# Kernel tuning notes

Hardware: AMD Instinct MI355X
Metric: run time of the kernel (lower is better)

The kernel has to match this reference:

```python
import jax, jax.numpy as jnp
from jax import lax
import numpy as np

D_MODEL = 1024
BATCH = 8
SEQ = 4096
DEPTH = 4

GRID_W = 64
CTX_LEN = 256
D_MIX = D_MODEL
CONV_W = D_MIX // 4
CONV_GROUPS = 4
CONV_K = 31
GLA_W = D_MIX // 4
GLA_HEADS = 4
GLA_DV = GLA_W // GLA_HEADS
GLA_DK = GLA_DV // 2
GLA_RANK = 16
GLA_GATE_NORM = 16.0
GLA_CHUNK = 64
ATT_W = D_MIX - CONV_W - GLA_W
HEAD_DIM = 64
N_HEADS = ATT_W // HEAD_DIM
N_KV_HEADS = 2
Q_BLOCK = 128
ROPE_BASE = 10000.0
ROT_FREQS = HEAD_DIM // 4
D_FF = 2816
N_MOD = 9
EPS = 1e-6
IN_SIZES = (CONV_W, CONV_W, GLA_HEADS * GLA_DK, GLA_HEADS * GLA_DK, GLA_W, GLA_W,
            GLA_RANK, GLA_RANK, ATT_W, N_KV_HEADS * HEAD_DIM, N_KV_HEADS * HEAD_DIM)
IN_WIDTH = sum(IN_SIZES)


def rms_norm(x, g):
    xf = x.astype(jnp.float32)
    y = xf * lax.rsqrt(jnp.mean(xf * xf, axis=-1, keepdims=True) + EPS)
    return (y * g.astype(jnp.float32)).astype(x.dtype)


def pre(x, mod, j, g):
    return rms_norm(x, g) * (1 + mod[:, :, 3 * j + 1]) + mod[:, :, 3 * j]


def half_ffn(x, mod, j, g, w1, w2):
    gu = pre(x, mod, j, g) @ w1
    a, u = jnp.split(gu, 2, axis=-1)
    return x + 0.5 * mod[:, :, 3 * j + 2] * ((jax.nn.silu(a) * u) @ w2)


def split_proj(p):
    idx = np.cumsum(np.array(IN_SIZES))[:-1].tolist()
    return jnp.split(p, idx, axis=-1)


def conv_module(a, gate, w_dw, b_dw, g, b):
    h = a * jax.nn.sigmoid(gate)
    h = lax.conv_general_dilated(h, w_dw[:, None, :].astype(h.dtype), window_strides=(1,),
                                 padding=[(CONV_K // 2, CONV_K // 2)],
                                 dimension_numbers=('NWC', 'WIO', 'NWC'),
                                 feature_group_count=CONV_W) + b_dw
    B, T, C = h.shape
    hf = h.astype(jnp.float32).reshape(B, T, CONV_GROUPS, C // CONV_GROUPS)
    mu = jnp.mean(hf, axis=-1, keepdims=True)
    var = jnp.mean(jnp.square(hf - mu), axis=-1, keepdims=True)
    hf = ((hf - mu) * lax.rsqrt(var + EPS)).reshape(B, T, C) * g + b
    return jax.nn.silu(hf).astype(a.dtype)


def gla_inputs(p, w_gate, b_gate):
    B, T, _ = p[2].shape
    f = lambda t, d: t.astype(jnp.float32).reshape(B, T, GLA_HEADS, d)
    q = f(p[2], GLA_DK) * (GLA_DK ** -0.5)
    k = f(p[3], GLA_DK)
    v = f(p[4], GLA_DV)
    la_f = f(jax.nn.log_sigmoid(p[6].astype(jnp.float32) @ w_gate[0].astype(jnp.float32)
                                 + b_gate[0].astype(jnp.float32)) / GLA_GATE_NORM, GLA_DK)
    la_b = f(jax.nn.log_sigmoid(p[7].astype(jnp.float32) @ w_gate[1].astype(jnp.float32)
                                 + b_gate[1].astype(jnp.float32)) / GLA_GATE_NORM, GLA_DK)
    return q, k, v, la_f, la_b


def gla_chunked(q, k, v, log_a, s0):
    B, T, H, DK = q.shape
    DV = v.shape[-1]
    C = GLA_CHUNK
    N = T // C
    q = q.reshape(B, N, C, H, DK)
    k = k.reshape(B, N, C, H, DK)
    v = v.reshape(B, N, C, H, DV)
    bcum = jnp.cumsum(log_a.reshape(B, N, C, H, DK), axis=2)
    b_last = bcum[:, :, -1]
    q_e = q * jnp.exp(bcum)
    k_e = k * jnp.exp(-bcum)
    k_end = k * jnp.exp(b_last[:, :, None] - bcum)
    mask = jnp.tril(jnp.ones((C, C), dtype=bool))
    att = jnp.where(mask, jnp.einsum('bnihd,bnjhd->bnhij', q_e, k_e), 0.0)
    o = jnp.einsum('bnhij,bnjhv->bnihv', att, v)
    ds = jnp.einsum('bnjhd,bnjhv->bnhdv', k_end, v)
    decay = jnp.exp(b_last)

    def step(s, inp):
        dec, d = inp
        return dec[..., None] * s + d, s

    s_fin, s_start = lax.scan(step, s0, (jnp.moveaxis(decay, 1, 0), jnp.moveaxis(ds, 1, 0)))
    s_start = jnp.moveaxis(s_start, 0, 1)
    o = o + jnp.einsum('bnihd,bnhdv->bnihv', q_e, s_start)
    return o.reshape(B, T, H, DV), s_fin


def gla_bidir(q, k, v, la_f, la_b, s0_f, s0_b):
    flip = lambda t: jnp.flip(t, axis=1)
    o_f, s_f = gla_chunked(q, k, v, la_f, s0_f)
    o_b, s_b = gla_chunked(flip(q), flip(k), flip(v), flip(la_b), s0_b)
    return o_f + flip(o_b), s_f, s_b


def gla_output(o, r, g):
    B, T = r.shape[:2]
    on = rms_norm(o, g).reshape(B, T, GLA_W)
    return (on * jax.nn.silu(r.astype(jnp.float32))).astype(r.dtype)


def rope2d(x, cos, sin):
    B, T, H, HD = x.shape
    xr = x.reshape(B, T, H, 2, 2, HD // 4)
    x1, x2 = xr[..., 0, :], xr[..., 1, :]
    c, s = cos[:, None], sin[:, None]
    out = jnp.stack([x1 * c - x2 * s, x2 * c + x1 * s], axis=-2)
    return out.reshape(B, T, H, HD).astype(x.dtype)


def group_q(q):
    B, T, H, HD = q.shape
    return (q * (HD ** -0.5)).reshape(B, T, N_KV_HEADS, H // N_KV_HEADS, HD)


def attend(qi, k, v):
    s = jnp.einsum('bqkgd,bskd->bkgqs', qi, k).astype(jnp.float32)
    p = jax.nn.softmax(s, axis=-1).astype(v.dtype)
    return jnp.einsum('bkgqs,bskd->bqkgd', p, v)


def attention_latent(q, k_all, v_all):
    B, S = q.shape[:2]
    nb = S // Q_BLOCK
    qg = group_q(q)
    qb = jnp.moveaxis(qg.reshape(B, nb, Q_BLOCK, *qg.shape[2:]), 1, 0)
    o = lax.map(lambda qi: attend(qi, k_all, v_all), qb)
    return jnp.moveaxis(o, 0, 1).reshape(B, S, ATT_W)


def token_mix(hx, hc, cos, sin, w_in, w_out, w_dw, b_dw, cn_g, cn_b, w_gate, b_gate,
              gla_g, qn_g, kn_g, last):
    B, S, _ = hx.shape
    L = hc.shape[1]
    px = split_proj(hx @ w_in)
    pc = split_proj(hc @ w_in)
    conv_x = conv_module(px[0], px[1], w_dw, b_dw, cn_g, cn_b)
    qx, kx, vx, lfx, lbx = gla_inputs(px, w_gate, b_gate)
    qc, kc, vc, lfc, lbc = gla_inputs(pc, w_gate, b_gate)
    zeros = jnp.zeros((B, GLA_HEADS, GLA_DK, GLA_DV), jnp.float32)
    o_c, s_f, s_b = gla_bidir(qc, kc, vc, lfc, lbc, zeros, zeros)
    o_x, _, _ = gla_bidir(qx, kx, vx, lfx, lbx, s_f, s_b)
    gla_x = gla_output(o_x, px[5], gla_g)
    aqx = rope2d(rms_norm(px[8].reshape(B, S, N_HEADS, HEAD_DIM), qn_g), cos, sin)
    akx = rope2d(rms_norm(px[9].reshape(B, S, N_KV_HEADS, HEAD_DIM), kn_g), cos, sin)
    avx = px[10].reshape(B, S, N_KV_HEADS, HEAD_DIM)
    akc = rms_norm(pc[9].reshape(B, L, N_KV_HEADS, HEAD_DIM), kn_g)
    avc = pc[10].reshape(B, L, N_KV_HEADS, HEAD_DIM)
    k_all = jnp.concatenate([akc, akx], axis=1)
    v_all = jnp.concatenate([avc, avx], axis=1)
    att_x = attention_latent(aqx, k_all, v_all)
    y_x = jnp.concatenate([conv_x, gla_x, att_x], axis=-1) @ w_out
    if last:
        return y_x, None
    conv_c = conv_module(pc[0], pc[1], w_dw, b_dw, cn_g, cn_b)
    gla_c = gla_output(o_c, pc[5], gla_g)
    aqc = rms_norm(pc[8].reshape(B, L, N_HEADS, HEAD_DIM), qn_g)
    att_c = attend(group_q(aqc), akc, avc).reshape(B, L, ATT_W)
    y_c = jnp.concatenate([conv_c, gla_c, att_c], axis=-1) @ w_out
    return y_x, y_c


def layer(x, ctx, mod_x, mod_c, cos, sin, g_norm, w_ffn_in, w_ffn_out, w_in, w_out, w_dw, b_dw,
          cn_g, cn_b, w_gate, b_gate, gla_g, qn_g, kn_g, last):
    x = half_ffn(x, mod_x, 0, g_norm[0], w_ffn_in[0], w_ffn_out[0])
    ctx = half_ffn(ctx, mod_c, 0, g_norm[0], w_ffn_in[0], w_ffn_out[0])
    hx = pre(x, mod_x, 1, g_norm[1])
    hc = pre(ctx, mod_c, 1, g_norm[1])
    y_x, y_c = token_mix(hx, hc, cos, sin, w_in, w_out, w_dw, b_dw, cn_g, cn_b, w_gate, b_gate,
                         gla_g, qn_g, kn_g, last)
    x = x + mod_x[:, :, 5] * y_x
    x = half_ffn(x, mod_x, 2, g_norm[2], w_ffn_in[1], w_ffn_out[1])
    if not last:
        ctx = ctx + mod_c[:, :, 5] * y_c
        ctx = half_ffn(ctx, mod_c, 2, g_norm[2], w_ffn_in[1], w_ffn_out[1])
    return x, ctx


def setup_inputs(seed: int = 0) -> dict:
    key = jax.random.key(seed)
    ks = jax.random.split(key, 20)
    nrm = lambda k, shape, s: jax.random.normal(k, shape, jnp.float32) * s
    D = D_MODEL
    return {
        "x": nrm(ks[0], (BATCH, SEQ, D), 1.0),
        "c": nrm(ks[1], (BATCH, D), 1.0),
        "ctx": nrm(ks[2], (BATCH, CTX_LEN, D), 1.0),
        "c_ctx": nrm(ks[3], (D,), 1.0),
        "w_ada": nrm(ks[4], (DEPTH, D, N_MOD * D), 0.5 * D ** -0.5),
        "b_ada": nrm(ks[5], (DEPTH, N_MOD * D), 0.02),
        "g_norm": 1.0 + nrm(ks[6], (DEPTH, 3, D), 0.02),
        "w_ffn_in": nrm(ks[7], (DEPTH, 2, D, 2 * D_FF), D ** -0.5),
        "w_ffn_out": nrm(ks[8], (DEPTH, 2, D_FF, D), D_FF ** -0.5),
        "w_in": nrm(ks[9], (DEPTH, D, IN_WIDTH), D ** -0.5),
        "w_out": nrm(ks[10], (DEPTH, D_MIX, D), D_MIX ** -0.5),
        "w_dw": nrm(ks[11], (DEPTH, CONV_K, CONV_W), CONV_K ** -0.5),
        "b_dw": nrm(ks[12], (DEPTH, CONV_W), 0.02),
        "conv_norm_g": 1.0 + nrm(ks[13], (DEPTH, CONV_W), 0.02),
        "conv_norm_b": nrm(ks[14], (DEPTH, CONV_W), 0.02),
        "w_gla_gate": nrm(ks[15], (DEPTH, 2, GLA_RANK, GLA_HEADS * GLA_DK), GLA_RANK ** -0.5),
        "b_gla_gate": nrm(ks[16], (DEPTH, 2, GLA_HEADS * GLA_DK), 0.1),
        "gla_norm_g": 1.0 + nrm(ks[17], (DEPTH, GLA_HEADS, GLA_DV), 0.02),
        "q_norm_g": 1.0 + nrm(ks[18], (DEPTH, HEAD_DIM), 0.02),
        "k_norm_g": 1.0 + nrm(ks[19], (DEPTH, HEAD_DIM), 0.02),
    }


def reference(x, c, ctx, c_ctx, w_ada, b_ada, g_norm, w_ffn_in, w_ffn_out, w_in, w_out, w_dw, b_dw,
              conv_norm_g, conv_norm_b, w_gla_gate, b_gla_gate, gla_norm_g, q_norm_g, k_norm_g):
    B, S, D = x.shape
    rows_n = S // GRID_W
    row = jnp.repeat(jnp.arange(rows_n), GRID_W).astype(jnp.float32)
    col = jnp.tile(jnp.arange(GRID_W), rows_n).astype(jnp.float32)
    freqs = ROPE_BASE ** (-jnp.arange(ROT_FREQS, dtype=jnp.float32) / ROT_FREQS)
    ang = jnp.stack([row[:, None] * freqs, col[:, None] * freqs], axis=1)
    cos, sin = jnp.cos(ang), jnp.sin(ang)
    sc = jax.nn.silu(c)
    scc = jax.nn.silu(c_ctx)
    for i in range(DEPTH):
        last = i == DEPTH - 1
        mod_x = (sc @ w_ada[i] + b_ada[i]).reshape(B, 1, N_MOD, D)
        mod_c = (scc @ w_ada[i] + b_ada[i]).reshape(1, 1, N_MOD, D)
        x, ctx = layer(x, ctx, mod_x, mod_c, cos, sin, g_norm[i], w_ffn_in[i], w_ffn_out[i],
                       w_in[i], w_out[i], w_dw[i], b_dw[i], conv_norm_g[i], conv_norm_b[i],
                       w_gla_gate[i], b_gla_gate[i], gla_norm_g[i], q_norm_g[i], k_norm_g[i], last)
    return x
```

## Files before the change

kernel.hip:

```cpp
#include <hip/hip_runtime.h>
#include <hip/hip_cooperative_groups.h>
#include <cstdio>
#include <cstdint>
namespace cg = cooperative_groups;
__device__ __forceinline__ int opaque_tid() { int t = threadIdx.x; asm volatile("" : "+v"(t)); return t; }
namespace pg8 {
#define PG8_LAS __attribute__((address_space(3)))
typedef unsigned short bf16_t;
typedef short bf16x8 __attribute__((ext_vector_type(8)));
typedef float f32x4 __attribute__((ext_vector_type(4)));
typedef unsigned u32x4 __attribute__((ext_vector_type(4)));
constexpr int BM = 256, BK = 64, HALF = 128, HTB = HALF * BK * 2  , STAGE_BYTES = 8 * HTB, NXCD = 8, WGM = 8;

__host__ __device__ __forceinline__ int lds_byte(int r, int c) { const int st = (r >> 4) * 2 + (c >> 5), rr = r & 15, cc = c & 31, ob = rr * 64 + cc * 2; return st * 1024 + (ob ^ (((ob >> 9) & 1) << 5)); }
__host__ __device__ __forceinline__ void stage_rc(int b, int& R, int& C) { const int st = b / 1024, sb = b % 1024, swz = sb ^ (((sb >> 9) & 1) << 5); R = (st >> 1) * 16 + swz / 64; C = (st & 1) * 32 + (swz % 64) / 2; }
__host__ __device__ __forceinline__ int perm32(int rho) { const int n = rho >> 4, i = rho & 15; return 8 * (i >> 2) + 4 * n + (i & 3); }

struct Unit { int pm, pn; };
struct Gemm { const bf16_t* A; const bf16_t* Bt; int M, N, K; };

struct StaticOrder {
    int nM, nN, nwg, G, c;
    __host__ __device__ void init(int M, int N, int G_, int c_) { nM = M / BM; nN = N / BM; nwg = nM * nN; G = G_; c = c_; }
    __host__ __device__ bool next(int i, Unit& u) const {
        const long L = (long)i * G + c; if (L >= nwg) return false;
        int wgid = (int)L; { const int q = nwg / NXCD, r = nwg % NXCD, xcd = wgid % NXCD, off = wgid / NXCD; wgid = (xcd < r ? xcd * (q + 1) : r * (q + 1) + (xcd - r) * q) + off; }
        const int nig = WGM * nN, gid = wgid / nig, fm = gid * WGM, gsz = (nM - fm) < WGM ? (nM - fm) : WGM;
        u.pm = fm + ((wgid % nig) % gsz); u.pn = (wgid % nig) / gsz; return true;
    }
    __device__ __forceinline__ void a_ready(const Unit&) const {}
    __device__ __forceinline__ void done(const Unit&) const {}
};

constexpr int PF_OFF = 132096, PF_SLOT = 2048;
struct PrefOrder : StaticOrder {
    PG8_LAS unsigned char* pf; const float* ssq; const float* sw; int MXr; mutable int cnt;
    __device__ __forceinline__ void a_ready(const Unit& u) const {
        const int t = threadIdx.x, w = __builtin_amdgcn_readfirstlane(t >> 6), lane = t & 63; const int slot = cnt & 1; ++cnt;
        const int rowt = u.pm * BM, bidx = rowt >= MXr ? 8 : (rowt >> 12);
        const float* src = (w < 4) ? ssq + rowt + w * 64 + lane : sw + (size_t)bidx * 5632 + u.pn * BM + (w - 4) * 64 + lane;
        __builtin_amdgcn_global_load_lds((const unsigned*)src, (PG8_LAS unsigned*)(pf + slot * PF_SLOT + w * 256), 4, 0, 0);
    }
};
typedef float cvt_f32x2_t __attribute__((ext_vector_type(2))); typedef __bf16 cvt_bf16x2_t __attribute__((ext_vector_type(2)));
__device__ __forceinline__ unsigned cvt_pk_bf16(float lo, float hi) { const cvt_f32x2_t v = {lo, hi}; const cvt_bf16x2_t b = __builtin_convertvector(v, cvt_bf16x2_t); return __builtin_bit_cast(unsigned, b); }
typedef float f32x2 __attribute__((ext_vector_type(2)));
__device__ __forceinline__ float silu_f(float v) { return v * __builtin_amdgcn_rcpf(1.0f + __expf(-v)); }
struct EpiStore {
    static constexpr bool PERM = true, AFTER_DRAIN = false;
    bf16_t* O; int ldc; PG8_LAS unsigned char* pf; mutable int cnt;
    __device__ __forceinline__ void operator()(const f32x4 (&acc)[2][2][4][2], const Unit& u, int wr, int wc, int fr, int fq) const {
        const int rowt = u.pm * BM; PG8_LAS const float* sl = (PG8_LAS const float*)(pf + (cnt & 1) * PF_SLOT); ++cnt;
        const int row0 = rowt + wr * 64 + fr, col0 = u.pn * BM + wc * 32 + 8 * fq;
        f32x4 sv[2][2];
#pragma unroll
        for (int bj = 0; bj < 2; ++bj)
#pragma unroll
            for (int n = 0; n < 2; ++n) sv[bj][n] = *(PG8_LAS const f32x4*)(sl + 256 + wc * 32 + 8 * fq + bj * HALF + 4 * n);
#pragma unroll
        for (int ai = 0; ai < 2; ++ai)
#pragma unroll
            for (int m = 0; m < 4; ++m) { const int row = row0 + ai * HALF + m * 16; bf16_t* rowp = O + (size_t)row * ldc + col0;
                const float rs = __builtin_amdgcn_rsqf(sl[row - rowt] * (1.0f / 1024.0f) + 1e-6f);
#pragma unroll
                for (int bj = 0; bj < 2; ++bj) { const f32x4 v0 = acc[ai][bj][m][0] * rs + sv[bj][0], v1 = acc[ai][bj][m][1] * rs + sv[bj][1];
                    u32x4 w; w.x = cvt_pk_bf16(v0[0], v0[1]); w.y = cvt_pk_bf16(v0[2], v0[3]); w.z = cvt_pk_bf16(v1[0], v1[1]); w.w = cvt_pk_bf16(v1[2], v1[3]);
                    *(u32x4*)(rowp + bj * HALF) = w; } }
    }
};
struct EpiSwiGLU {
    static constexpr bool PERM = true, AFTER_DRAIN = false;
    bf16_t* O; int ldc; PG8_LAS unsigned char* pf; mutable int cnt;
    __device__ __forceinline__ void operator()(const f32x4 (&acc)[2][2][4][2], const Unit& u, int wr, int wc, int fr, int fq) const {
        const int rowt = u.pm * BM; PG8_LAS const float* sl = (PG8_LAS const float*)(pf + (cnt & 1) * PF_SLOT); ++cnt;
        const int row0 = rowt + wr * 64 + fr, col0 = u.pn * HALF + wc * 32 + 8 * fq;
        f32x4 sv[2][2];
#pragma unroll
        for (int bj = 0; bj < 2; ++bj)
#pragma unroll
            for (int n = 0; n < 2; ++n) sv[bj][n] = *(PG8_LAS const f32x4*)(sl + 256 + wc * 32 + 8 * fq + bj * HALF + 4 * n);
#pragma unroll
        for (int ai = 0; ai < 2; ++ai)
#pragma unroll
            for (int m = 0; m < 4; ++m) { const int row = row0 + ai * HALF + m * 16; bf16_t* rowp = O + (size_t)row * ldc + col0;
                const float rs = __builtin_amdgcn_rsqf(sl[row - rowt] * (1.0f / 1024.0f) + 1e-6f);
                const f32x4 a0 = acc[ai][0][m][0] * rs + sv[0][0], a1 = acc[ai][0][m][1] * rs + sv[0][1], u0 = acc[ai][1][m][0] * rs + sv[1][0], u1 = acc[ai][1][m][1] * rs + sv[1][1];
                u32x4 w; w.x = cvt_pk_bf16(silu_f(a0[0]) * u0[0], silu_f(a0[1]) * u0[1]); w.y = cvt_pk_bf16(silu_f(a0[2]) * u0[2], silu_f(a0[3]) * u0[3]);
                w.z = cvt_pk_bf16(silu_f(a1[0]) * u1[0], silu_f(a1[1]) * u1[1]); w.w = cvt_pk_bf16(silu_f(a1[2]) * u1[2], silu_f(a1[3]) * u1[3]);
                *(u32x4*)rowp = w; }
    }
};
typedef _Float16 h16x8 __attribute__((ext_vector_type(8)));
typedef float f32x8 __attribute__((ext_vector_type(8)));
struct EpiRes {
    static constexpr bool PERM = true, AFTER_DRAIN = false;
    float* outF; _Float16* XR; int dstf32; const float* gate; float coef; int MXr;
    bf16_t* XSp; float* ssq; const float* gn; const float* scn; int doxs;
    __device__ __forceinline__ void operator()(const f32x4 (&acc)[2][2][4][2], const Unit& u, int wr, int wc, int fr, int fq) const {
        const int rowt = u.pm * BM; const bool isc = rowt >= MXr; const bool XS = doxs != 0;
        const int bidx = isc ? 8 : (rowt >> 12);
        char* outb = (char*)(outF + (size_t)rowt * 1024);
        char* xrb = (char*)(XR + (size_t)rowt * 1024);
        char* xsb = (char*)(XSp + (size_t)rowt * 1024); float* sqb = ssq + rowt;
        const int col0 = u.pn * BM + wc * 32 + 8 * fq;
        const float* g = gate + (size_t)bidx * 9216 + col0;
        const unsigned lo = (unsigned)((wr * 64 + fr) * 1024 + col0);
        float ss[2][4];
#pragma unroll
        for (int ai = 0; ai < 2; ++ai)
#pragma unroll
            for (int m = 0; m < 4; ++m) ss[ai][m] = 0.f;
#pragma unroll
        for (int bj = 0; bj < 2; ++bj) {
            u32x4 xin[2][4];
#pragma unroll
            for (int ai = 0; ai < 2; ++ai)
#pragma unroll
                for (int m = 0; m < 4; ++m) xin[ai][m] = *(const u32x4*)(xrb + (lo + (unsigned)((ai * HALF + m * 16) * 1024 + bj * HALF)) * 2u);
            f32x4 gv[2], gs[2];
#pragma unroll
            for (int n = 0; n < 2; ++n) { gv[n] = *(const f32x4*)(g + bj * HALF + 4 * n) * coef;
                if (XS) gs[n] = *(const f32x4*)(gn + col0 + bj * HALF + 4 * n) * (*(const f32x4*)(scn + (size_t)bidx * 9216 + col0 + bj * HALF + 4 * n) + 1.0f); }
#pragma unroll
            for (int ai = 0; ai < 2; ++ai)
#pragma unroll
                for (int m = 0; m < 4; ++m) { const unsigned eo = lo + (unsigned)((ai * HALF + m * 16) * 1024 + bj * HALF); f32x4 xv[2];
                    { const f32x8 t = __builtin_convertvector(__builtin_bit_cast(h16x8, xin[ai][m]), f32x8); xv[0] = (f32x4){t[0], t[1], t[2], t[3]}; xv[1] = (f32x4){t[4], t[5], t[6], t[7]}; }
                    xv[0] += gv[0] * acc[ai][bj][m][0]; xv[1] += gv[1] * acc[ai][bj][m][1];
                    if (dstf32) { *(f32x4*)(outb + eo * 4u) = xv[0]; *(f32x4*)(outb + eo * 4u + 16u) = xv[1]; }
                    else { const f32x8 t = {xv[0][0], xv[0][1], xv[0][2], xv[0][3], xv[1][0], xv[1][1], xv[1][2], xv[1][3]}; *(h16x8*)(xrb + eo * 2u) = __builtin_convertvector(t, h16x8); }
                    if (XS) { ss[ai][m] += (xv[0][0] * xv[0][0] + xv[0][1] * xv[0][1]) + (xv[0][2] * xv[0][2] + xv[0][3] * xv[0][3]) + (xv[1][0] * xv[1][0] + xv[1][1] * xv[1][1]) + (xv[1][2] * xv[1][2] + xv[1][3] * xv[1][3]);
                        const f32x4 y0 = xv[0] * gs[0], y1 = xv[1] * gs[1];
                        u32x4 w; w.x = cvt_pk_bf16(y0[0], y0[1]); w.y = cvt_pk_bf16(y0[2], y0[3]); w.z = cvt_pk_bf16(y1[0], y1[1]); w.w = cvt_pk_bf16(y1[2], y1[3]);
                        *(u32x4*)(xsb + eo * 2u) = w; } }
        }
        if (XS) {
#pragma unroll
            for (int ai = 0; ai < 2; ++ai)
// ... 395 lines not shown
}
__device__ __forceinline__ void phase0(KA a, LDSP unsigned char* lds, int tid, int lane, int wave, int bid, int G) {
    unsigned char* ws = a->ws;
    LDSP float* scr = (LDSP float*)(lds + wave * 8704);
    const int gw = bid * 8 + wave, NGW = G * 8;
    constexpr int I1 = 16 * 176, I2 = 44 * 32, I3 = 16 * 65, I4 = 16 * 32, LI = 2 * I1 + 2 * I2 + I3 + I4;
    for (int it = gw; it < DEPTH * LI; it += NGW) {
        const int l = it / LI; int r = it % LI;
        if (r < 2 * I1) { const int f = r / I1, rr = r % I1, kb = rr / 176, nb = rr % 176, nsrc = nb * 32; const bool isu = nsrc >= DFF; const int j = isu ? nsrc - DFF : nsrc;
            transpose_item(a->in[I_WFI] + (size_t)(l * 2 + f) * DM * 2 * DFF, DM, 2 * DFF, (bf16_t*)(ws + WS_W1T) + (size_t)(l * 2 + f) * W1T_SZ, kb, nsrc, 256 * (j >> 7) + (isu ? 128 : 0) + (j & 127), scr, lane); continue; }
        r -= 2 * I1;
        if (r < 2 * I2) { const int f = r / I2, rr = r % I2, kb = rr / 32, nb = rr % 32;
            transpose_item(a->in[I_WFO] + (size_t)(l * 2 + f) * DFF * DM, DFF, DM, (bf16_t*)(ws + WS_W2T) + (size_t)(l * 2 + f) * W2T_SZ, kb, nb * 32, nb * 32, scr, lane); continue; }
        r -= 2 * I2;
        if (r < I3) { const int kb = r / 65, nb = r % 65;
            transpose_item(a->in[I_WIN] + (size_t)l * DM * INW, DM, INW, (bf16_t*)(ws + WS_WINT) + (size_t)l * WINT_SZ, kb, nb * 32, nb * 32, scr, lane); continue; }
        r -= I3;
        { const int kb = r / 32, nb = r % 32;
            transpose_item(a->in[I_WOUT] + (size_t)l * DM * DM, DM, DM, (bf16_t*)(ws + WS_WOT) + (size_t)l * WOT_SZ, kb, nb * 32, nb * 32, scr, lane); }
    }
    { constexpr int PV = (INWP - INW) * DM * 2 / 16;
        for (int i = bid * 512 + tid; i < DEPTH * PV; i += G * 512) { const int l = i / PV, r = i % PV;
            ((u32x4*)((bf16_t*)(ws + WS_WINT) + (size_t)l * WINT_SZ + (size_t)INW * DM))[r] = (u32x4){0u, 0u, 0u, 0u}; } }
    { float* SSQ = (float*)(ws + WS_SSQ); for (int i = bid * 512 + tid; i < DEPTH * 3 * MALL; i += G * 512) SSQ[i] = 0.f; }
    __syncthreads();
    LDSP float* S = (LDSP float*)(lds + 69632);
    LDSP float* red = (LDSP float*)(lds + 106496);
    for (int i = tid; i < 9 * 1024; i += 512) { const int r = i >> 10, k = i & 1023; const float cv = r < 8 ? a->in[I_C][r * 1024 + k] : a->in[I_CCTX][k]; S[i] = cv * sigm(cv); }
    __syncthreads();
    float* MOD = (float*)(ws + WS_MOD);
    for (int it = bid; it < DEPTH * 144; it += G) {
        const int l = it / 144, n0 = (it % 144) * 64;
        const float* Wp = a->in[I_WADA] + (size_t)l * DM * 9216 + n0 + lane;
        float acc[9];
#pragma unroll
        for (int r = 0; r < 9; ++r) acc[r] = 0.f;
#pragma unroll 8
        for (int kk = 0; kk < 128; ++kk) { const int k = wave * 128 + kk; const float w = Wp[(size_t)k * 9216];
#pragma unroll
            for (int r = 0; r < 9; ++r) acc[r] += S[r * 1024 + k] * w; }
#pragma unroll
        for (int r = 0; r < 9; ++r) red[(wave * 9 + r) * 64 + lane] = acc[r];
        __syncthreads();
        for (int o = tid; o < 576; o += 512) { const int r = o >> 6, ln = o & 63; float s = 0.f;
#pragma unroll
            for (int w = 0; w < 8; ++w) s += red[(w * 9 + r) * 64 + ln];
            MOD[(size_t)(l * 9 + r) * 9216 + n0 + ln] = s + a->in[I_BADA][l * 9216 + n0 + ln]; }
        __syncthreads();
    }
}
__device__ __forceinline__ void phase1(KA a, LDSP unsigned char* lds, int tid, int lane, int wave, int bid, int G) {
    const float* MOD = (const float*)(a->ws + WS_MOD); bf16_t* XN = (bf16_t*)(a->ws + WS_XN); float* SSQ = (float*)(a->ws + WS_SSQ); float* SW = (float*)(a->ws + WS_SW);
    const float* g = a->in[I_GNORM];
    for (int m = bid * 8 + wave; m < MALL; m += G * 8) {
        const bool isc = m >= MX;
        const float* xr = isc ? a->in[I_CTX] + (size_t)(m - MX) * DM : a->in[I_X] + (size_t)m * DM;
        const float* md = MOD + (size_t)(isc ? 8 : (m >> 12)) * 9216;
        f32x4 v[4]; float ss = 0.f;
#pragma unroll
        for (int q = 0; q < 4; ++q) { v[q] = ((const f32x4*)xr)[lane + 64 * q]; ss += (v[q].x * v[q].x + v[q].y * v[q].y) + (v[q].z * v[q].z + v[q].w * v[q].w); }
        ss = wave_sum(ss);
        if (lane == 0) SSQ[m] = ss;
#pragma unroll
        for (int q = 0; q < 4; ++q) { const int col = 4 * lane + 256 * q;
            const f32x4 y = v[q] * *(const f32x4*)(g + col) * (*(const f32x4*)(md + 1024 + col) + 1.0f);
            u32x2 o; o.x = pk2(y.x, y.y); o.y = pk2(y.z, y.w);
            *(u32x2*)(XN + (size_t)m * DM + col) = o;
            typedef _Float16 h16x4 __attribute__((ext_vector_type(4)));
            *(h16x4*)((_Float16*)(a->ws + WS_CAT) + (size_t)m * DM + col) = __builtin_convertvector(v[q], h16x4); }
    }
    LDSP float* SH = (LDSP float*)lds;
    constexpr int RPL = 2 * DFF + INWP + 2 * DFF;
#pragma unroll 1
    for (int l = 0; l < DEPTH; ++l) {
        __syncthreads();
        for (int i = tid; i < 27 * 256; i += 512) { const int v = i >> 8, j = v / 9, bi = v % 9, c4 = (i & 255) * 4; *(LDSP f32x4*)(SH + v * 1024 + c4) = *(const f32x4*)(MOD + (size_t)(l * 9 + bi) * 9216 + (3 * j) * 1024 + c4); }
        __syncthreads();
        const bf16_t* w0b = (const bf16_t*)(a->ws + WS_W1T) + (size_t)(l * 2) * W1T_SZ; const bf16_t* w1b = (const bf16_t*)(a->ws + WS_WINT) + (size_t)l * WINT_SZ; const bf16_t* w2b = (const bf16_t*)(a->ws + WS_W1T) + (size_t)(l * 2 + 1) * W1T_SZ;
#define SW_ROWPTR(rr) ((rr) < 2 * DFF ? w0b + (size_t)(rr) * DM : ((rr) < 2 * DFF + INWP ? w1b + (size_t)((rr) - 2 * DFF) * DM : w2b + (size_t)((rr) - 2 * DFF - INWP) * DM))
        u32x4 nx0 = {0u, 0u, 0u, 0u}, nx1 = {0u, 0u, 0u, 0u};
        { const int r0 = bid * 8 + wave; if (r0 < RPL) { const bf16_t* p = SW_ROWPTR(r0); nx0 = *(const u32x4*)(p + lane * 8); nx1 = *(const u32x4*)(p + 512 + lane * 8); } }
#pragma unroll 1
        for (int r = bid * 8 + wave; r < RPL; r += G * 8) {
            float w0[8], w1[8]; unpack8(nx0, w0); unpack8(nx1, w1);
            { const int rn = r + G * 8; if (rn < RPL) { const bf16_t* p = SW_ROWPTR(rn); nx0 = *(const u32x4*)(p + lane * 8); nx1 = *(const u32x4*)(p + 512 + lane * 8); } }
            const int j = r < 2 * DFF ? 0 : (r < 2 * DFF + INWP ? 1 : 2), rj = r - (j == 0 ? 0 : (j == 1 ? 2 * DFF : 2 * DFF + INWP));
#pragma unroll
            for (int bi = 0; bi < 9; ++bi) { LDSP const float* sh = SH + (j * 9 + bi) * 1024 + lane * 8;
                const f32x4 s0 = *(LDSP const f32x4*)(sh), s1 = *(LDSP const f32x4*)(sh + 4), s2 = *(LDSP const f32x4*)(sh + 512), s3 = *(LDSP const f32x4*)(sh + 516);
                float d = (w0[0] * s0.x + w0[1] * s0.y) + (w0[2] * s0.z + w0[3] * s0.w) + (w0[4] * s1.x + w0[5] * s1.y) + (w0[6] * s1.z + w0[7] * s1.w)
                        + (w1[0] * s2.x + w1[1] * s2.y) + (w1[2] * s2.z + w1[3] * s2.w) + (w1[4] * s3.x + w1[5] * s3.y) + (w1[6] * s3.z + w1[7] * s3.w);
                d = wave_sum(d);
                if (lane == 0) SW[((size_t)(l * 3 + j) * 9 + bi) * SWN + rj] = d; } }
#undef SW_ROWPTR
    }
    __syncthreads();
}
__device__ __forceinline__ void prep_phase(KA a, LDSP unsigned char* lds, int l, int tid, int lane, int wave, int bid, int G) {
    LDSP f32x2v* CS = (LDSP f32x2v*)(lds);
    for (int i = tid; i < 1024; i += 512) { const int pos = i >> 4, f = i & 15;
        const float freq = exp2f(-(float)f * (13.287712379549449f / 16.0f)); const float ang = (float)pos * freq;
        float rev = ang * 0.15915494309189535f; rev -= floorf(rev);
        CS[i] = (f32x2v){__builtin_amdgcn_cosf(rev), __builtin_amdgcn_sinf(rev)}; }
    __syncthreads();
    const bf16_t* P = (const bf16_t*)(a->ws + WS_HP); bf16_t* Q = (bf16_t*)(a->ws + WS_Q); bf16_t* Kb = (bf16_t*)(a->ws + WS_K); bf16_t* Vb = (bf16_t*)(a->ws + WS_V);
    const int sub = lane & 7, axis = sub >> 2, half = (sub >> 1) & 1, f0 = (sub & 1) * 8;
    float qg[8], kg[8];
#pragma unroll
    for (int e = 0; e < 8; ++e) { qg[e] = a->in[I_QNG][l * 64 + sub * 8 + e]; kg[e] = a->in[I_KNG][l * 64 + sub * 8 + e]; }
    u32x4 nq = {0u, 0u, 0u, 0u}, nk_ = {0u, 0u, 0u, 0u};
    { const int m0 = bid * 8 + wave; if (m0 < MALL) { nq = *(const u32x4*)(P + (size_t)m0 * INWP + PC_AQ + lane * 8); nk_ = *(const u32x4*)(P + (size_t)m0 * INWP + PC_AK + (lane & 31) * 8); } }
    for (int m = bid * 8 + wave; m < MALL; m += G * 8) {
        const u32x4 rawq = nq, rawk = nk_;
        { const int mn = m + G * 8; if (mn < MALL) { nq = *(const u32x4*)(P + (size_t)mn * INWP + PC_AQ + lane * 8); nk_ = *(const u32x4*)(P + (size_t)mn * INWP + PC_AK + (lane & 31) * 8); } }
        const bool lat = m < MX;
        const int b = lat ? (m >> 12) : ((m - MX) >> 8), t = lat ? (m & 4095) : 0, pos = lat ? (CTXL + t) : ((m - MX) & 255);
        const int p = axis ? (t & 63) : (t >> 6);
        const bf16_t* pr = P + (size_t)m * INWP;
        float x[8], y[8];
        { const u32x4 raw = rawq; unpack8(raw, x);
            float ss = 0.f;
#pragma unroll
            for (int e = 0; e < 8; ++e) ss += x[e] * x[e];
            ss += swz_xor<1>(ss); ss += swz_xor<2>(ss); ss += swz_xor<4>(ss);
            const float rstd = 1.0f / sqrtf(ss * (1.0f / 64.0f) + EPS);
#pragma unroll
            for (int e = 0; e < 8; ++e) y[e] = x[e] * rstd * qg[e];
            if (lat) {
#pragma unroll
                for (int e = 0; e < 8; ++e) { const float o = swz_xor<2>(y[e]); const f32x2v cs = CS[p * 16 + f0 + e]; x[e] = half ? (y[e] * cs.x + o * cs.y) : (y[e] * cs.x - o * cs.y); }
            } else {
#pragma unroll
                for (int e = 0; e < 8; ++e) x[e] = y[e];
            }
#pragma unroll
            for (int e = 0; e < 8; ++e) x[e] *= QSCALE;
            *(u32x4*)(Q + (size_t)m * 512 + lane * 8) = pack8(x); }
        { const u32x4 raw = rawk; unpack8(raw, x);
            float ss = 0.f;
#pragma unroll
            for (int e = 0; e < 8; ++e) ss += x[e] * x[e];
            ss += swz_xor<1>(ss); ss += swz_xor<2>(ss); ss += swz_xor<4>(ss);
            const float rstd = 1.0f / sqrtf(ss * (1.0f / 64.0f) + EPS);
#pragma unroll
            for (int e = 0; e < 8; ++e) y[e] = x[e] * rstd * kg[e];
            if (lat) {
#pragma unroll
                for (int e = 0; e < 8; ++e) { const float o = swz_xor<2>(y[e]); const f32x2v cs = CS[p * 16 + f0 + e]; x[e] = half ? (y[e] * cs.x + o * cs.y) : (y[e] * cs.x - o * cs.y); }
            } else {
#pragma unroll
                for (int e = 0; e < 8; ++e) x[e] = y[e];
            }
            const size_t kvrow = ((size_t)b * KVLEN + pos) * 128;
            if (lane < 16) *(u32x4*)(Kb + kvrow + lane * 8) = pack8(x);
            else if (lane < 32) *(u32x4*)(Vb + kvrow + (lane - 16) * 8) = raw; }
    }
    __syncthreads();
}
__device__ __forceinline__ void conv_phase(KA a, LDSP unsigned char* lds, int l, bool last, int tid, int lane, int bid, int G) {
    LDSP float* hs = (LDSP float*)lds;
    LDSP bf16_t* os = (LDSP bf16_t*)(lds + 94 * 256 * 4);
    const bf16_t* P = (const bf16_t*)(a->ws + WS_HP); bf16_t* CAT = (bf16_t*)a->out;
    const int c = tid & 255, hf = tid >> 8;
    float w[31];
#pragma unroll
    for (int k = 0; k < 31; ++k) w[k] = a->in[I_WDW][(size_t)(l * 31 + k) * 256 + c];
    const float bias = a->in[I_BDW][l * 256 + c], gg = a->in[I_CNG][l * 256 + c], bb = a->in[I_CNB][l * 256 + c];
// ... 106 lines not shown
    __syncthreads();
    const int dir = tid >> 8, seg = (tid >> 5) & 7, d = tid & 31;
    float p[8], qv[8], kv[8];
    { LDSP const float* Wg = (LDSP const float*)(B + GB_WG) + (dir * 16) * 128 + h * 32 + d; const float bg = ((LDSP const float*)(B + GB_BG))[dir * 128 + h * 32 + d];
        float wc[16];
#pragma unroll
        for (int r = 0; r < 16; ++r) wc[r] = Wg[r * 128];
        LDSP const float* gs = dir ? GBk : GF;
#pragma unroll
        for (int r = 0; r < 8; ++r) { const int i = dir ? 63 - (seg * 8 + r) : seg * 8 + r; kv[r] = Kf[i * 33 + d]; qv[r] = G3 ? Qf[i * 33 + d] : 0.f; }
        float run = 0.f;
#pragma unroll
        for (int hb = 0; hb < 2; ++hb) {
            f32x4 gq[4][4];
#pragma unroll
            for (int r = 0; r < 4; ++r) { const int i = dir ? 63 - (seg * 8 + hb * 4 + r) : seg * 8 + hb * 4 + r;
#pragma unroll
                for (int q = 0; q < 4; ++q) gq[r][q] = *(LDSP const f32x4*)(gs + i * 16 + 4 * q); }
#pragma unroll
            for (int r = 0; r < 4; ++r) { float z0 = bg, z1 = 0.f, z2 = 0.f, z3 = 0.f;
#pragma unroll
                for (int q = 0; q < 4; ++q) { z0 += gq[r][q].x * wc[4 * q]; z1 += gq[r][q].y * wc[4 * q + 1]; z2 += gq[r][q].z * wc[4 * q + 2]; z3 += gq[r][q].w * wc[4 * q + 3]; }
                const float z = (z0 + z1) + (z2 + z3);
                const float ls = fminf(z, 0.f) - __logf(1.0f + __expf(-fabsf(z)));
                run += ls * (1.0f / 16.0f); p[hb * 4 + r] = run; } }
        ((LDSP float*)(B + GB_TOT))[(dir * 8 + seg) * 32 + d] = run; }
    __syncthreads();
    float off = 0.f, bl = 0.f;
#pragma unroll
    for (int sg = 0; sg < 8; ++sg) { const float t = ((LDSP const float*)(B + GB_TOT))[(dir * 8 + sg) * 32 + d]; bl += t; off += (sg < seg) ? t : 0.f; }
    float o1[8], o2[8];
#pragma unroll
    for (int r = 0; r < 8; ++r) { const float bc = p[r] + off;
        if (G3) { o1[r] = qv[r] * 0.17677669529663687f * __expf(bc); o2[r] = kv[r] * __expf(-bc); }
        else { o1[r] = kv[r] * __expf(bl - bc); o2[r] = 0.f; } }
#pragma unroll
    for (int r = 0; r < 8; ++r) { const int i = dir ? 63 - (seg * 8 + r) : seg * 8 + r;
        if (G3) { st_bf16(B, GB_QE + dir * 4096 + (i * 32 + d) * 2, o1[r]); st_bf16(B, GB_KE + dir * 4096 + (i * 32 + d) * 2, o2[r]); }
        else st_bf16(B, GB_KENDT + dir * (32 * KTP * 2) + (d * KTP + i) * 2, o1[r]); }
    if (!G3 && seg == 0) ((float*)(a->ws + WS_GDEC))[(((size_t)(b * 2 + dir) * NCH + c) * 4 + h) * 32 + d] = __expf(bl);
    __syncthreads();
}
__device__ __forceinline__ void gla_g1_phase(KA a, LDSP unsigned char* lds, int l, int tid, int bid, int G) {
    float* DS = (float*)(a->ws + WS_GDS);
    const int lane = tid & 63, w = tid >> 6, fr = lane & 15, fq = lane >> 4;
    for (int i = tid; i < 2 * 16 * 128; i += 512) ((LDSP float*)(lds + GB_WG))[i] = a->in[I_WGG][(size_t)l * 2 * 16 * 128 + i];
    if (tid < 256) ((LDSP float*)(lds + GB_BG))[tid] = a->in[I_BGG][l * 256 + tid];
    __syncthreads();
    GlaRegs R, Rn;
    if (bid < BATCH * NCH * 4) gla_issue<false>(a, Rn, nullptr, (bid >> 2) / NCH, (bid >> 2) % NCH, bid & 3, tid);
    for (int it = bid; it < BATCH * NCH * 4; it += G) {
        const int h = it & 3, c = (it >> 2) % NCH, b = (it >> 2) / NCH;
        R = Rn;
        { const int itn = it + G; if (itn < BATCH * NCH * 4) gla_issue<false>(a, Rn, nullptr, (itn >> 2) / NCH, (itn >> 2) % NCH, itn & 3, tid); }
        gla_stage<false>(a, lds, R, l, b, c, h, tid);
        const int dir = w >> 2, dt = (w >> 1) & 1;
        const size_t ci = ((size_t)(b * 2 + dir) * NCH + c) * 4 + h;
        gbf16x8 af[2];
#pragma unroll
        for (int sx = 0; sx < 2; ++sx) af[sx] = *(LDSP const gbf16x8*)(lds + GB_KENDT + dir * (32 * KTP * 2) + ((dt * 16 + fr) * KTP + sx * 32 + fq * 8) * 2);
#pragma unroll
        for (int t = 0; t < 2; ++t) { const int vt = (w & 1) * 2 + t; f32x4 acc = {0.f, 0.f, 0.f, 0.f};
#pragma unroll
            for (int sx = 0; sx < 2; ++sx) { const gbf16x8 bf = *(LDSP const gbf16x8*)(lds + GB_VT + ((vt * 16 + fr) * VTP + sx * 32 + fq * 8) * 2);
                acc = __builtin_amdgcn_mfma_f32_16x16x32_bf16(af[sx], bf, acc, 0, 0, 0); }
#pragma unroll
            for (int r = 0; r < 4; ++r) DS[ci * 2048 + (size_t)(dt * 16 + fq * 4 + r) * 64 + vt * 16 + fr] = acc[r]; }
        __syncthreads();
    }
}
__device__ __forceinline__ void gla_g2_phase(KA a, int tid, int bid, int G) {
    float* DS = (float*)(a->ws + WS_GDS); const float* DEC = (const float*)(a->ws + WS_GDEC);
    for (int e = bid * 512 + tid; e < BATCH * 2 * 4 * 2048; e += G * 512) {
        const int dv = e & 2047, h = (e >> 11) & 3, dir = (e >> 13) & 1, b = e >> 14, d = dv >> 6;
        float S = 0.f;
#pragma unroll 4
        for (int st = 0; st < NCH; ++st) { const int c = dir ? (st < 4 ? 3 - st : 71 - st) : st;
            const size_t ci = ((size_t)(b * 2 + dir) * NCH + c) * 4 + h;
            const float dsv = DS[ci * 2048 + dv], dec = DEC[ci * 32 + d];
            DS[ci * 2048 + dv] = S; S = dec * S + dsv; }
    }
}
__device__ __forceinline__ void gla_g3_phase(KA a, LDSP unsigned char* lds, int l, bool last, int tid, int bid, int G) {
    const bf16_t* P = (const bf16_t*)(a->ws + WS_HP); bf16_t* CAT = (bf16_t*)a->out;
    const int lane = tid & 63, w = tid >> 6, fr = lane & 15, fq = lane >> 4, it_ = w >> 1;
    for (int i = tid; i < 2 * 16 * 128; i += 512) ((LDSP float*)(lds + GB_WG))[i] = a->in[I_WGG][(size_t)l * 2 * 16 * 128 + i];
    if (tid < 256) ((LDSP float*)(lds + GB_BG))[tid] = a->in[I_BGG][l * 256 + tid];
    __syncthreads();
    const int c_lo = last ? 4 : 0, ncs = NCH - c_lo, nit = BATCH * ncs * 4;
    GlaRegs R, Rn;
    if (bid < nit) gla_issue<true>(a, Rn, a->in[I_GLAG] + (size_t)l * 256, (bid >> 2) / ncs, c_lo + (bid >> 2) % ncs, bid & 3, tid);
    for (int it = bid; it < nit; it += G) {
        const int h = it & 3, c = c_lo + (it >> 2) % ncs, b = (it >> 2) / ncs;
        R = Rn;
        { const int itn = it + G; if (itn < nit) gla_issue<true>(a, Rn, a->in[I_GLAG] + (size_t)l * 256, (itn >> 2) / ncs, c_lo + (itn >> 2) % ncs, itn & 3, tid); }
        gla_stage<true>(a, lds, R, l, b, c, h, tid);
        gbf16x8 qf[2];
#pragma unroll
        for (int dir = 0; dir < 2; ++dir) { qf[dir] = *(LDSP const gbf16x8*)(lds + GB_QE + dir * 4096 + ((it_ * 16 + fr) * 32 + fq * 8) * 2);
#pragma unroll
            for (int t = 0; t < 2; ++t) { const int jt = (w & 1) * 2 + t;
                const gbf16x8 kf = *(LDSP const gbf16x8*)(lds + GB_KE + dir * 4096 + ((jt * 16 + fr) * 32 + fq * 8) * 2);
                const f32x4 z = {0.f, 0.f, 0.f, 0.f};
                const f32x4 s4 = __builtin_amdgcn_mfma_f32_16x16x32_bf16(qf[dir], kf, z, 0, 0, 0);
#pragma unroll
                for (int r = 0; r < 4; ++r) { const int i = it_ * 16 + fq * 4 + r, j = jt * 16 + fr; const bool keep = dir ? (j >= i) : (j <= i);
                    st_bf16(lds, GB_ATT + dir * (64 * ATP * 2) + (i * ATP + j) * 2, keep ? s4[r] : 0.f); } } }
        __syncthreads();
#pragma unroll
        for (int t = 0; t < 2; ++t) { const int vt = (w & 1) * 2 + t; f32x4 acc = {0.f, 0.f, 0.f, 0.f};
#pragma unroll
            for (int dir = 0; dir < 2; ++dir) {
#pragma unroll
                for (int sx = 0; sx < 2; ++sx) { const gbf16x8 af = *(LDSP const gbf16x8*)(lds + GB_ATT + dir * (64 * ATP * 2) + ((it_ * 16 + fr) * ATP + sx * 32 + fq * 8) * 2);
                    const gbf16x8 bf = *(LDSP const gbf16x8*)(lds + GB_VT + ((vt * 16 + fr) * VTP + sx * 32 + fq * 8) * 2);
                    acc = __builtin_amdgcn_mfma_f32_16x16x32_bf16(af, bf, acc, 0, 0, 0); }
                const gbf16x8 sf = *(LDSP const gbf16x8*)(lds + GB_S0T + dir * 4096 + ((vt * 16 + fr) * 32 + fq * 8) * 2);
                acc = __builtin_amdgcn_mfma_f32_16x16x32_bf16(qf[dir], sf, acc, 0, 0, 0); }
#pragma unroll
            for (int r = 0; r < 4; ++r) ((LDSP float*)(lds + GB_O))[(it_ * 16 + fq * 4 + r) * OP_ + vt * 16 + fr] = acc[r]; }
        __syncthreads();
        { const int i = tid >> 3, vg = tid & 7;
            const f32x4 o0 = *(LDSP const f32x4*)(lds + GB_O + (i * OP_ + vg * 8) * 4), o1 = *(LDSP const f32x4*)(lds + GB_O + (i * OP_ + vg * 8 + 4) * 4);
            float ss = (o0.x * o0.x + o0.y * o0.y) + (o0.z * o0.z + o0.w * o0.w) + (o1.x * o1.x + o1.y * o1.y) + (o1.z * o1.z + o1.w * o1.w);
            ss += swz_xor<1>(ss); ss += swz_xor<2>(ss); ss += swz_xor<4>(ss);
            const float rstd = 1.0f / sqrtf(ss * (1.0f / 64.0f) + EPS);
            const int row = gla_row(b, c, i);
            const float gg[8] = {R.gg[0].x, R.gg[0].y, R.gg[0].z, R.gg[0].w, R.gg[1].x, R.gg[1].y, R.gg[1].z, R.gg[1].w};
            float r[8]; unpack8(R.rg, r);
            float y[8] = {o0.x, o0.y, o0.z, o0.w, o1.x, o1.y, o1.z, o1.w};
#pragma unroll
            for (int e = 0; e < 8; ++e) y[e] = y[e] * rstd * gg[e] * (r[e] * sigm(r[e]));
            *(u32x4*)(CAT + (size_t)row * DM + 256 + h * 64 + vg * 8) = pack8(y); }
    }
}
__device__ __forceinline__ void ctx_gemm_res(KA a, LDSP unsigned char* lds, const bf16_t* A, const bf16_t* Bt, int K, const float* gate, float coef,
                                             _Float16* XR, bf16_t* XS, float* ssq, const float* gn, const float* scn, int tid, int bid, int G) {
    const int lane = tid & 63, w = tid >> 6, wm = w >> 1, wn = w & 1, fr = lane & 15, fq = lane >> 4;
    LDSP unsigned char* As = lds; LDSP unsigned char* Bs = lds + 18432; LDSP float* Cs = (LDSP float*)(lds + 32768);
    const int nk = K / 64, lr = tid >> 3, lc = (tid & 7) * 8;
    for (int u = bid; u < 256; u += G) {
        int tm = u >> 4, tn = u & 15;
        if (G == 256) { const int x = u & 7, sl = u >> 3; tm = (x & 3) * 4 + (sl >> 3); tn = (x >> 2) * 8 + (sl & 7); }
        const size_t row0 = (size_t)MX + tm * 128; const int col0 = tn * 64;
        const bf16_t* ap0 = A + (row0 + lr) * K + lc; const bf16_t* ap1 = ap0 + (size_t)64 * K; const bf16_t* bp = Bt + (size_t)(col0 + lr) * K + lc;
        u32x4 ra0[4], ra1[4], rb[4];
#pragma unroll
        for (int q = 0; q < 4; ++q) { ra0[q] = *(const u32x4*)(ap0 + q * 64); ra1[q] = *(const u32x4*)(ap1 + q * 64); rb[q] = *(const u32x4*)(bp + q * 64); }
        f32x4 acc[2][2];
#pragma unroll
        for (int mt = 0; mt < 2; ++mt)
#pragma unroll
            for (int nt = 0; nt < 2; ++nt) acc[mt][nt] = (f32x4){0.f, 0.f, 0.f, 0.f};
#pragma unroll 1
        for (int kt = 0; kt < nk; kt += 4) {
#pragma unroll
            for (int q = 0; q < 4; ++q) {
                *(LDSP u32x4*)(As + (lr * 72 + lc) * 2) = ra0[q]; *(LDSP u32x4*)(As + ((64 + lr) * 72 + lc) * 2) = ra1[q]; *(LDSP u32x4*)(Bs + (lr * 72 + lc) * 2) = rb[q];
                __syncthreads();
                if (kt + q + 4 < nk) { ra0[q] = *(const u32x4*)(ap0 + (kt + q + 4) * 64); ra1[q] = *(const u32x4*)(ap1 + (kt + q + 4) * 64); rb[q] = *(const u32x4*)(bp + (kt + q + 4) * 64); }
#pragma unroll
                for (int ks = 0; ks < 2; ++ks) { gbf16x8 af[2], bf[2];
#pragma unroll
                    for (int mt = 0; mt < 2; ++mt) af[mt] = *(LDSP const gbf16x8*)(As + ((wm * 32 + mt * 16 + fr) * 72 + ks * 32 + fq * 8) * 2);
#pragma unroll
                    for (int nt = 0; nt < 2; ++nt) bf[nt] = *(LDSP const gbf16x8*)(Bs + ((wn * 32 + nt * 16 + fr) * 72 + ks * 32 + fq * 8) * 2);
#pragma unroll
                    for (int mt = 0; mt < 2; ++mt)
#pragma unroll
                        for (int nt = 0; nt < 2; ++nt) acc[mt][nt] = __builtin_amdgcn_mfma_f32_16x16x32_bf16(af[mt], bf[nt], acc[mt][nt], 0, 0, 0); }
                __syncthreads();
            }
        }
// ... 207 lines not shown
```

Baseline: 8.157 ms.

## Software-pipeline loads in norm, rope, GLA phases and batch epilogue rsqrt

Several latency-hiding tweaks are applied across the fused kernel. The GEMM epilogues compute all row rsqrt scales up front. The RMSNorm phase prefetches the next row's input into registers before reducing the current one. Compiler barriers pin the rope phase's next-row prefetch ordering. The GLA chunk loops stage the current chunk before issuing the next prefetch, and all LDS fragment loads are hoisted ahead of the MFMA chains. These raise register pressure and reorder memory ops, which could lower occupancy.

```diff
diff --git a/kernel.hip b/kernel.hip
--- a/kernel.hip
+++ b/kernel.hip
@@ -57,11 +57,16 @@
         for (int bj = 0; bj < 2; ++bj)
 #pragma unroll
             for (int n = 0; n < 2; ++n) sv[bj][n] = *(PG8_LAS const f32x4*)(sl + 256 + wc * 32 + 8 * fq + bj * HALF + 4 * n);
+        float rsv[2][4];
 #pragma unroll
         for (int ai = 0; ai < 2; ++ai)
 #pragma unroll
+            for (int m = 0; m < 4; ++m) rsv[ai][m] = __builtin_amdgcn_rsqf(sl[wr * 64 + fr + ai * HALF + m * 16] * (1.0f / 1024.0f) + 1e-6f);
+#pragma unroll
+        for (int ai = 0; ai < 2; ++ai)
+#pragma unroll
             for (int m = 0; m < 4; ++m) { const int row = row0 + ai * HALF + m * 16; bf16_t* rowp = O + (size_t)row * ldc + col0;
-                const float rs = __builtin_amdgcn_rsqf(sl[row - rowt] * (1.0f / 1024.0f) + 1e-6f);
+                const float rs = rsv[ai][m];
 #pragma unroll
                 for (int bj = 0; bj < 2; ++bj) { const f32x4 v0 = acc[ai][bj][m][0] * rs + sv[bj][0], v1 = acc[ai][bj][m][1] * rs + sv[bj][1];
                     u32x4 w; w.x = cvt_pk_bf16(v0[0], v0[1]); w.y = cvt_pk_bf16(v0[2], v0[3]); w.z = cvt_pk_bf16(v1[0], v1[1]); w.w = cvt_pk_bf16(v1[2], v1[3]);
@@ -79,11 +84,16 @@
         for (int bj = 0; bj < 2; ++bj)
 #pragma unroll
             for (int n = 0; n < 2; ++n) sv[bj][n] = *(PG8_LAS const f32x4*)(sl + 256 + wc * 32 + 8 * fq + bj * HALF + 4 * n);
+        float rsv[2][4];
 #pragma unroll
         for (int ai = 0; ai < 2; ++ai)
 #pragma unroll
+            for (int m = 0; m < 4; ++m) rsv[ai][m] = __builtin_amdgcn_rsqf(sl[wr * 64 + fr + ai * HALF + m * 16] * (1.0f / 1024.0f) + 1e-6f);
+#pragma unroll
+        for (int ai = 0; ai < 2; ++ai)
+#pragma unroll
             for (int m = 0; m < 4; ++m) { const int row = row0 + ai * HALF + m * 16; bf16_t* rowp = O + (size_t)row * ldc + col0;
-                const float rs = __builtin_amdgcn_rsqf(sl[row - rowt] * (1.0f / 1024.0f) + 1e-6f);
+                const float rs = rsv[ai][m];
                 const f32x4 a0 = acc[ai][0][m][0] * rs + sv[0][0], a1 = acc[ai][0][m][1] * rs + sv[0][1], u0 = acc[ai][1][m][0] * rs + sv[1][0], u1 = acc[ai][1][m][1] * rs + sv[1][1];
                 u32x4 w; w.x = cvt_pk_bf16(silu_f(a0[0]) * u0[0], silu_f(a0[1]) * u0[1]); w.y = cvt_pk_bf16(silu_f(a0[2]) * u0[2], silu_f(a0[3]) * u0[3]);
                 w.z = cvt_pk_bf16(silu_f(a1[0]) * u1[0], silu_f(a1[1]) * u1[1]); w.w = cvt_pk_bf16(silu_f(a1[2]) * u1[2], silu_f(a1[3]) * u1[3]);
@@ -585,13 +595,19 @@
 __device__ __forceinline__ void phase1(KA a, LDSP unsigned char* lds, int tid, int lane, int wave, int bid, int G) {
     const float* MOD = (const float*)(a->ws + WS_MOD); bf16_t* XN = (bf16_t*)(a->ws + WS_XN); float* SSQ = (float*)(a->ws + WS_SSQ); float* SW = (float*)(a->ws + WS_SW);
     const float* g = a->in[I_GNORM];
+    f32x4 nv[4];
+    { const int m0 = bid * 8 + wave; if (m0 < MALL) { const float* xr0 = m0 >= MX ? a->in[I_CTX] + (size_t)(m0 - MX) * DM : a->in[I_X] + (size_t)m0 * DM;
+#pragma unroll
+        for (int q = 0; q < 4; ++q) nv[q] = ((const f32x4*)xr0)[lane + 64 * q]; } }
     for (int m = bid * 8 + wave; m < MALL; m += G * 8) {
         const bool isc = m >= MX;
-        const float* xr = isc ? a->in[I_CTX] + (size_t)(m - MX) * DM : a->in[I_X] + (size_t)m * DM;
         const float* md = MOD + (size_t)(isc ? 8 : (m >> 12)) * 9216;
         f32x4 v[4]; float ss = 0.f;
 #pragma unroll
-        for (int q = 0; q < 4; ++q) { v[q] = ((const f32x4*)xr)[lane + 64 * q]; ss += (v[q].x * v[q].x + v[q].y * v[q].y) + (v[q].z * v[q].z + v[q].w * v[q].w); }
+        for (int q = 0; q < 4; ++q) { v[q] = nv[q]; ss += (v[q].x * v[q].x + v[q].y * v[q].y) + (v[q].z * v[q].z + v[q].w * v[q].w); }
+        { const int mn = m + G * 8; if (mn < MALL) { const float* xrn = mn >= MX ? a->in[I_CTX] + (size_t)(mn - MX) * DM : a->in[I_X] + (size_t)mn * DM;
+#pragma unroll
+            for (int q = 0; q < 4; ++q) nv[q] = ((const f32x4*)xrn)[lane + 64 * q]; } }
         ss = wave_sum(ss);
         if (lane == 0) SSQ[m] = ss;
 #pragma unroll
@@ -645,7 +661,9 @@
     { const int m0 = bid * 8 + wave; if (m0 < MALL) { nq = *(const u32x4*)(P + (size_t)m0 * INWP + PC_AQ + lane * 8); nk_ = *(const u32x4*)(P + (size_t)m0 * INWP + PC_AK + (lane & 31) * 8); } }
     for (int m = bid * 8 + wave; m < MALL; m += G * 8) {
         const u32x4 rawq = nq, rawk = nk_;
+        asm volatile("" :: "v"(rawq), "v"(rawk) : "memory");
         { const int mn = m + G * 8; if (mn < MALL) { nq = *(const u32x4*)(P + (size_t)mn * INWP + PC_AQ + lane * 8); nk_ = *(const u32x4*)(P + (size_t)mn * INWP + PC_AK + (lane & 31) * 8); } }
+        asm volatile("" ::: "memory");
         const bool lat = m < MX;
         const int b = lat ? (m >> 12) : ((m - MX) >> 8), t = lat ? (m & 4095) : 0, pos = lat ? (CTXL + t) : ((m - MX) & 255);
         const int p = axis ? (t & 63) : (t >> 6);
@@ -858,8 +876,10 @@
     for (int it = bid; it < BATCH * NCH * 4; it += G) {
         const int h = it & 3, c = (it >> 2) % NCH, b = (it >> 2) / NCH;
         R = Rn;
+        gla_stage<false>(a, lds, R, l, b, c, h, tid);
+        asm volatile("" ::: "memory");
         { const int itn = it + G; if (itn < BATCH * NCH * 4) gla_issue<false>(a, Rn, nullptr, (itn >> 2) / NCH, (itn >> 2) % NCH, itn & 3, tid); }
-        gla_stage<false>(a, lds, R, l, b, c, h, tid);
+        asm volatile("" ::: "memory");
         const int dir = w >> 2, dt = (w >> 1) & 1;
         const size_t ci = ((size_t)(b * 2 + dir) * NCH + c) * 4 + h;
         gbf16x8 af[2];
@@ -899,32 +919,51 @@
     for (int it = bid; it < nit; it += G) {
         const int h = it & 3, c = c_lo + (it >> 2) % ncs, b = (it >> 2) / ncs;
         R = Rn;
+        gla_stage<true>(a, lds, R, l, b, c, h, tid);
+        asm volatile("" ::: "memory");
         { const int itn = it + G; if (itn < nit) gla_issue<true>(a, Rn, a->in[I_GLAG] + (size_t)l * 256, (itn >> 2) / ncs, c_lo + (itn >> 2) % ncs, itn & 3, tid); }
-        gla_stage<true>(a, lds, R, l, b, c, h, tid);
-        gbf16x8 qf[2];
+        asm volatile("" ::: "memory");
+        gbf16x8 qf[2], kf[2][2];
 #pragma unroll
         for (int dir = 0; dir < 2; ++dir) { qf[dir] = *(LDSP const gbf16x8*)(lds + GB_QE + dir * 4096 + ((it_ * 16 + fr) * 32 + fq * 8) * 2);
 #pragma unroll
+            for (int t = 0; t < 2; ++t) kf[dir][t] = *(LDSP const gbf16x8*)(lds + GB_KE + dir * 4096 + ((((w & 1) * 2 + t) * 16 + fr) * 32 + fq * 8) * 2); }
+        f32x4 s4[2][2];
+#pragma unroll
+        for (int dir = 0; dir < 2; ++dir)
+#pragma unroll
+            for (int t = 0; t < 2; ++t) { const f32x4 z = {0.f, 0.f, 0.f, 0.f}; s4[dir][t] = __builtin_amdgcn_mfma_f32_16x16x32_bf16(qf[dir], kf[dir][t], z, 0, 0, 0); }
+#pragma unroll
+        for (int dir = 0; dir < 2; ++dir)
+#pragma unroll
             for (int t = 0; t < 2; ++t) { const int jt = (w & 1) * 2 + t;
-                const gbf16x8 kf = *(LDSP const gbf16x8*)(lds + GB_KE + dir * 4096 + ((jt * 16 + fr) * 32 + fq * 8) * 2);
-                const f32x4 z = {0.f, 0.f, 0.f, 0.f};
-                const f32x4 s4 = __builtin_amdgcn_mfma_f32_16x16x32_bf16(qf[dir], kf, z, 0, 0, 0);
 #pragma unroll
                 for (int r = 0; r < 4; ++r) { const int i = it_ * 16 + fq * 4 + r, j = jt * 16 + fr; const bool keep = dir ? (j >= i) : (j <= i);
-                    st_bf16(lds, GB_ATT + dir * (64 * ATP * 2) + (i * ATP + j) * 2, keep ? s4[r] : 0.f); } } }
+                    st_bf16(lds, GB_ATT + dir * (64 * ATP * 2) + (i * ATP + j) * 2, keep ? s4[dir][t][r] : 0.f); } }
         __syncthreads();
-#pragma unroll
-        for (int t = 0; t < 2; ++t) { const int vt = (w & 1) * 2 + t; f32x4 acc = {0.f, 0.f, 0.f, 0.f};
-#pragma unroll
-            for (int dir = 0; dir < 2; ++dir) {
-#pragma unroll
-                for (int sx = 0; sx < 2; ++sx) { const gbf16x8 af = *(LDSP const gbf16x8*)(lds + GB_ATT + dir * (64 * ATP * 2) + ((it_ * 16 + fr) * ATP + sx * 32 + fq * 8) * 2);
-                    const gbf16x8 bf = *(LDSP const gbf16x8*)(lds + GB_VT + ((vt * 16 + fr) * VTP + sx * 32 + fq * 8) * 2);
-                    acc = __builtin_amdgcn_mfma_f32_16x16x32_bf16(af, bf, acc, 0, 0, 0); }
-                const gbf16x8 sf = *(LDSP const gbf16x8*)(lds + GB_S0T + dir * 4096 + ((vt * 16 + fr) * 32 + fq * 8) * 2);
-                acc = __builtin_amdgcn_mfma_f32_16x16x32_bf16(qf[dir], sf, acc, 0, 0, 0); }
-#pragma unroll
-            for (int r = 0; r < 4; ++r) ((LDSP float*)(lds + GB_O))[(it_ * 16 + fq * 4 + r) * OP_ + vt * 16 + fr] = acc[r]; }
+        { gbf16x8 af[2][2], bfv[2][2], sf[2][2];
+#pragma unroll
+            for (int dir = 0; dir < 2; ++dir)
+#pragma unroll
+                for (int sx = 0; sx < 2; ++sx) af[dir][sx] = *(LDSP const gbf16x8*)(lds + GB_ATT + dir * (64 * ATP * 2) + ((it_ * 16 + fr) * ATP + sx * 32 + fq * 8) * 2);
+#pragma unroll
+            for (int t = 0; t < 2; ++t) { const int vt = (w & 1) * 2 + t;
+#pragma unroll
+                for (int sx = 0; sx < 2; ++sx) bfv[t][sx] = *(LDSP const gbf16x8*)(lds + GB_VT + ((vt * 16 + fr) * VTP + sx * 32 + fq * 8) * 2);
+#pragma unroll
+                for (int dir = 0; dir < 2; ++dir) sf[t][dir] = *(LDSP const gbf16x8*)(lds + GB_S0T + dir * 4096 + ((vt * 16 + fr) * 32 + fq * 8) * 2); }
+            f32x4 acc[2];
+#pragma unroll
+            for (int t = 0; t < 2; ++t) { acc[t] = (f32x4){0.f, 0.f, 0.f, 0.f};
+#pragma unroll
+                for (int dir = 0; dir < 2; ++dir) {
+#pragma unroll
+                    for (int sx = 0; sx < 2; ++sx) acc[t] = __builtin_amdgcn_mfma_f32_16x16x32_bf16(af[dir][sx], bfv[t][sx], acc[t], 0, 0, 0);
+                    acc[t] = __builtin_amdgcn_mfma_f32_16x16x32_bf16(qf[dir], sf[t][dir], acc[t], 0, 0, 0); } }
+#pragma unroll
+            for (int t = 0; t < 2; ++t) { const int vt = (w & 1) * 2 + t;
+#pragma unroll
+                for (int r = 0; r < 4; ++r) ((LDSP float*)(lds + GB_O))[(it_ * 16 + fq * 4 + r) * OP_ + vt * 16 + fr] = acc[t][r]; } }
         __syncthreads();
         { const int i = tid >> 3, vg = tid & 7;
             const f32x4 o0 = *(LDSP const f32x4*)(lds + GB_O + (i * OP_ + vg * 8) * 4), o1 = *(LDSP const f32x4*)(lds + GB_O + (i * OP_ + vg * 8 + 4) * 4);
```

After: 8.142 ms. Within noise of the previous version (-0.2%).
